# Kernel optimization log

Hardware: AMD Instinct MI355X
Metric: run time of the kernel (lower is better)

Reference implementation:

```python
"""Hybrid macaron decoder layer (Hymba-style parallel head groups).

Per layer:
  x = x + 1/2 * SwiGLU_1(RMSNorm(x))
  h = RMSNorm(x); [A | B] = split(h @ W_in)
      A: dilated sliding-window softmax attention with ALiBi, LongNet mixture of
         (window, dilation) = (128,1), (512,4), (2048,16), merged by softmax denominators
      B: chunked gated DeltaNet with short causal conv on q/k/v, per-head decay,
         output gated RMSNorm
  x = x + W_out @ concat(A_out, B_out)
  x = x + 1/2 * SwiGLU_2(RMSNorm(x))
final RMSNorm.

Inputs: x (BATCH, SEQ, D_MODEL) float32; per-layer weights stacked on a leading DEPTH axis.
Output: (BATCH, SEQ, D_MODEL).
"""
import jax
import jax.numpy as jnp
from jax import lax
import numpy as np

D_MODEL = 1024
BATCH = 4
SEQ = 4096
DEPTH = 1

ATTN_HEADS = 8
ATTN_HEAD_DIM = 64
ATTN_WIDTH = ATTN_HEADS * ATTN_HEAD_DIM
DILATED_PATTERNS = ((128, 1), (512, 4), (2048, 16))
ATTN_BLOCK = 128
DN_HEADS = 4
DN_HEAD_DIM = 128
DN_WIDTH = DN_HEADS * DN_HEAD_DIM
DN_CHUNK = 64
CONV_WIDTH = 4
MIX_WIDTH = ATTN_WIDTH + DN_WIDTH
IN_SECTIONS = (ATTN_WIDTH, ATTN_WIDTH, ATTN_WIDTH, DN_WIDTH, DN_WIDTH, DN_WIDTH, DN_HEADS, DN_HEADS, DN_WIDTH)
IN_COLS = sum(IN_SECTIONS)
D_FF = 2816
NORM_EPS = 1e-6
L2_EPS = 1e-6
INIT_NOISE = 0.02


def rms_norm(x, gain):
    xf = x.astype(jnp.float32)
    y = xf * lax.rsqrt(jnp.mean(xf * xf, axis=-1, keepdims=True) + NORM_EPS)
    return (y * gain.astype(jnp.float32)).astype(x.dtype)


def swiglu(h, w_gate, w_up, w_down):
    return (jax.nn.silu(h @ w_gate) * (h @ w_up)) @ w_down


def alibi_slopes(n_heads):
    return jnp.asarray(np.array([2.0 ** (-8.0 * (i + 1) / n_heads) for i in range(n_heads)], dtype=np.float32))


def dilated_window_attention(q, k, v, slopes, window, dilation):
    """Causal dilated sliding window: query t attends to t - j*dilation, j = 0..window/dilation.

    q, k, v: (B, S, H, Dh) float32. Keys are gathered by stride: the sequence is split into
    `dilation` residue classes, inside each a plain banded window of window/dilation steps.
    Returns normalised output (B,S,H,Dh), row max (B,S,H), softmax denominator (B,S,H).
    """
    B, S, H, Dh = q.shape
    L = S // dilation
    W = window // dilation
    nb = -(-L // ATTN_BLOCK)
    Lp = nb * ATTN_BLOCK

    def residues(t):
        return t.reshape(B, L, dilation, H, Dh).transpose(0, 2, 3, 1, 4).reshape(B * dilation, H, L, Dh)

    qr = jnp.pad(residues(q), ((0, 0), (0, 0), (0, Lp - L), (0, 0))).reshape(B * dilation, H, nb, ATTN_BLOCK, Dh)

    def band(t):
        t = jnp.pad(residues(t), ((0, 0), (0, 0), (ATTN_BLOCK, Lp - L), (0, 0)))
        t = t.reshape(B * dilation, H, nb + 1, ATTN_BLOCK, Dh)
        return jnp.concatenate([t[:, :, :-1], t[:, :, 1:]], axis=3)

    kb, vb = band(k), band(v)
    s = jnp.einsum('zhnqd,zhnkd->zhnqk', qr, kb) * (Dh ** -0.5)
    qi = jnp.arange(ATTN_BLOCK)[:, None]
    kj = jnp.arange(2 * ATTN_BLOCK)[None, :]
    steps = qi + ATTN_BLOCK - kj
    key_idx = jnp.arange(nb)[:, None, None] * ATTN_BLOCK + kj - ATTN_BLOCK
    valid = (steps >= 0) & (steps <= W) & (key_idx >= 0)
    bias = -slopes[:, None, None, None] * (steps * dilation).astype(jnp.float32)
    s = jnp.where(valid, s + bias, -jnp.inf)
    m = jnp.max(s, axis=-1)
    p = jnp.exp(s - m[..., None])
    l = jnp.sum(p, axis=-1)
    o = jnp.einsum('zhnqk,zhnkd->zhnqd', p, vb) / l[..., None]

    def back(t):
        extra = t.shape[4:]
        t = t.reshape(B, dilation, H, Lp, *extra)[:, :, :, :L]
        perm = (0, 3, 1, 2) + tuple(range(4, 4 + len(extra)))
        return t.transpose(perm).reshape(B, S, H, *extra)

    return back(o), back(m), back(l)


def dilated_attention(q, k, v):
    """LongNet mixture of dilations: outputs weighted by their softmax denominators."""
    slopes = alibi_slopes(q.shape[2])
    outs, maxes, denoms = [], [], []
    for window, dilation in DILATED_PATTERNS:
        o, m, l = dilated_window_attention(q, k, v, slopes, window, dilation)
        outs.append(o)
        maxes.append(m)
        denoms.append(l)
    m_all = jnp.stack(maxes)
    wts = jnp.stack(denoms) * jnp.exp(m_all - jnp.max(m_all, axis=0, keepdims=True))
    return jnp.einsum('pbsh,pbshd->bshd', wts, jnp.stack(outs)) / jnp.sum(wts, axis=0)[..., None]


def gated_delta_rule(q, k, v, beta, g):
    """Chunked gated delta rule, S_t = a_t S_{t-1}(I - b_t k_t k_t^T) + b_t v_t k_t^T, o_t = S_t q_t.

    q, k: (B,S,H,Dk) unit-norm; v: (B,S,H,Dv); beta, g: (B,S,H), g = log a_t <= 0. All float32.
    """
    B, S, H, Dk = q.shape
    Dv = v.shape[-1]
    C = DN_CHUNK
    N = S // C

    def chunks(t):
        return jnp.moveaxis(t.reshape(B, N, C, H, *t.shape[3:]), 3, 1)

    q = chunks(q) * (Dk ** -0.5)
    k, v, beta = chunks(k), chunks(v), chunks(beta)
    g = jnp.cumsum(chunks(g), axis=-1)
    causal = jnp.tril(jnp.ones((C, C), dtype=bool))
    strict = jnp.tril(jnp.ones((C, C), dtype=bool), k=-1)
    decay = jnp.exp(jnp.where(causal, g[..., :, None] - g[..., None, :], -jnp.inf))
    k_beta = k * beta[..., None]
    a_mat = jnp.where(strict, jnp.einsum('bhnck,bhnjk->bhncj', k_beta, k) * decay, 0.0)
    eye = jnp.eye(C, dtype=q.dtype)
    rhs = jnp.concatenate([v * beta[..., None], k_beta * jnp.exp(g)[..., None]], axis=-1)
    sol = lax.linalg.triangular_solve(eye + a_mat, rhs, left_side=True, lower=True)
    u, w = sol[..., :Dv], sol[..., Dv:]
    attn_intra = jnp.where(causal, jnp.einsum('bhnck,bhnjk->bhncj', q, k) * decay, 0.0)

    def step(state, xs):
        q_n, k_n, u_n, w_n, g_n, a_n = xs
        v_new = u_n - jnp.einsum('bhck,bhkv->bhcv', w_n, state)
        o_n = (jnp.einsum('bhck,bhkv->bhcv', q_n * jnp.exp(g_n)[..., None], state)
               + jnp.einsum('bhcj,bhjv->bhcv', a_n, v_new))
        g_last = g_n[..., -1]
        k_dec = k_n * jnp.exp(g_last[..., None] - g_n)[..., None]
        state = state * jnp.exp(g_last)[..., None, None] + jnp.einsum('bhck,bhcv->bhkv', k_dec, v_new)
        return state, o_n

    xs = tuple(jnp.moveaxis(t, 2, 0) for t in (q, k, u, w, g, attn_intra))
    state0 = jnp.zeros((B, H, Dk, Dv), q.dtype)
    _, o = lax.scan(step, state0, xs)
    return o.transpose(1, 0, 3, 2, 4).reshape(B, S, H, Dv)


def hybrid_mixer(h, w_in, conv_w, a_log, dt_bias, dn_norm, w_out):
    """h: (B,S,D) normalised input -> (B,S,D) mixed output."""
    B, S, _ = h.shape
    f32 = jnp.float32
    split_points = np.cumsum(IN_SECTIONS)[:-1].tolist()
    aq, ak, av, dq, dk, dv, beta_raw, decay_raw, gate = jnp.split(h @ w_in, split_points, axis=-1)

    def attn_heads(t):
        return t.reshape(B, S, ATTN_HEADS, ATTN_HEAD_DIM).astype(f32)

    attn = dilated_attention(attn_heads(aq), attn_heads(ak), attn_heads(av))
    attn = attn.reshape(B, S, ATTN_WIDTH).astype(h.dtype)

    qkv = jnp.concatenate([dq, dk, dv], axis=-1)
    qkv_pad = jnp.pad(qkv, ((0, 0), (CONV_WIDTH - 1, 0), (0, 0)))
    conv = qkv_pad[:, 0:S] * conv_w[0]
    for j in range(1, CONV_WIDTH):
        conv = conv + qkv_pad[:, j:j + S] * conv_w[j]
    dq, dk, dv = jnp.split(jax.nn.silu(conv).astype(f32), 3, axis=-1)

    def dn_heads(t):
        return t.reshape(B, S, DN_HEADS, DN_HEAD_DIM)

    def l2n(t):
        return t * lax.rsqrt(jnp.sum(t * t, axis=-1, keepdims=True) + L2_EPS)

    beta = jax.nn.sigmoid(beta_raw.astype(f32))
    g = -jnp.exp(a_log.astype(f32)) * jax.nn.softplus(decay_raw.astype(f32) + dt_bias.astype(f32))
    o = gated_delta_rule(l2n(dn_heads(dq)), l2n(dn_heads(dk)), dn_heads(dv), beta, g)
    o = (o * lax.rsqrt(jnp.mean(o * o, axis=-1, keepdims=True) + NORM_EPS) * dn_norm.astype(f32)
         * jax.nn.silu(dn_heads(gate.astype(f32))))
    dn = o.reshape(B, S, DN_WIDTH).astype(h.dtype)

    return jnp.concatenate([attn, dn], axis=-1) @ w_out


def setup_inputs(seed: int = 0) -> dict:
    key = jax.random.key(seed)
    ks = jax.random.split(key, 17)
    f32 = jnp.float32
    L = DEPTH

    def normal(k, shape, scale):
        return jax.random.normal(k, shape, f32) * scale

    def gain(k, shape):
        return 1.0 + INIT_NOISE * jax.random.normal(k, shape, f32)

    dt = jnp.exp(jax.random.uniform(ks[9], (L, DN_HEADS), f32, float(np.log(1e-3)), float(np.log(1e-1))))
    return {
        "x": normal(ks[0], (BATCH, SEQ, D_MODEL), 1.0),
        "norm_ffn1": gain(ks[1], (L, D_MODEL)),
        "ffn1_gate": normal(ks[2], (L, D_MODEL, D_FF), D_MODEL ** -0.5),
        "ffn1_up": normal(ks[3], (L, D_MODEL, D_FF), D_MODEL ** -0.5),
        "ffn1_down": normal(ks[4], (L, D_FF, D_MODEL), D_FF ** -0.5),
        "norm_mix": gain(ks[5], (L, D_MODEL)),
        "w_in": normal(ks[6], (L, D_MODEL, IN_COLS), D_MODEL ** -0.5),
        "conv_w": normal(ks[7], (L, CONV_WIDTH, 3 * DN_WIDTH), CONV_WIDTH ** -0.5),
        "a_log": jnp.log(jax.random.uniform(ks[8], (L, DN_HEADS), f32, 1.0, 16.0)),
        "dt_bias": dt + jnp.log(-jnp.expm1(-dt)),
        "dn_norm": gain(ks[10], (L, DN_HEAD_DIM)),
        "w_out": normal(ks[11], (L, MIX_WIDTH, D_MODEL), MIX_WIDTH ** -0.5),
        "norm_ffn2": gain(ks[12], (L, D_MODEL)),
        "ffn2_gate": normal(ks[13], (L, D_MODEL, D_FF), D_MODEL ** -0.5),
        "ffn2_up": normal(ks[14], (L, D_MODEL, D_FF), D_MODEL ** -0.5),
        "ffn2_down": normal(ks[15], (L, D_FF, D_MODEL), D_FF ** -0.5),
        "norm_final": gain(ks[16], (D_MODEL,)),
    }


def reference(x, norm_ffn1, ffn1_gate, ffn1_up, ffn1_down, norm_mix, w_in, conv_w, a_log, dt_bias,
              dn_norm, w_out, norm_ffn2, ffn2_gate, ffn2_up, ffn2_down, norm_final):
    for i in range(DEPTH):
        x = x + 0.5 * swiglu(rms_norm(x, norm_ffn1[i]), ffn1_gate[i], ffn1_up[i], ffn1_down[i])
        x = x + hybrid_mixer(rms_norm(x, norm_mix[i]), w_in[i], conv_w[i], a_log[i], dt_bias[i],
                             dn_norm[i], w_out[i])
        x = x + 0.5 * swiglu(rms_norm(x, norm_ffn2[i]), ffn2_gate[i], ffn2_up[i], ffn2_down[i])
    return rms_norm(x, norm_final)
```

## Files before the change

### kernel.hip

```cpp
#include <hip/hip_runtime.h>
#include <hip/hip_cooperative_groups.h>
#include <cstdio>
#include <cstdint>
namespace cg = cooperative_groups;
namespace pg8 {
#define PG8_LAS __attribute__((address_space(3)))
typedef unsigned short bf16_t;
typedef short bf16x8 __attribute__((ext_vector_type(8)));
typedef float f32x4 __attribute__((ext_vector_type(4)));
typedef unsigned u32x4 __attribute__((ext_vector_type(4)));
constexpr int BM = 256, BK = 64, HALF = 128, HTB = HALF * BK * 2  , STAGE_BYTES = 8 * HTB, NXCD = 8, WGM = 8;

__host__ __device__ __forceinline__ int lds_byte(int r, int c) { const int st = (r >> 4) * 2 + (c >> 5), rr = r & 15, cc = c & 31, ob = rr * 64 + cc * 2; return st * 1024 + (ob ^ (((ob >> 9) & 1) << 5)); }
__host__ __device__ __forceinline__ void stage_rc(int b, int& R, int& C) { const int st = b / 1024, sb = b % 1024, swz = sb ^ (((sb >> 9) & 1) << 5); R = (st >> 1) * 16 + swz / 64; C = (st & 1) * 32 + (swz % 64) / 2; }
__host__ __device__ __forceinline__ int perm32(int rho) { const int n = rho >> 4, i = rho & 15; return 8 * (i >> 2) + 4 * n + (i & 3); }

struct Unit { int pm, pn; };
struct Gemm { const bf16_t* A; const bf16_t* Bt; int M, N, K; };

struct StaticOrder {
    int nM, nN, nwg, G, c;
    __host__ __device__ void init(int M, int N, int G_, int c_) { nM = M / BM; nN = N / BM; nwg = nM * nN; G = G_; c = c_; }
    __host__ __device__ bool next(int i, Unit& u) const {
        const long L = (long)i * G + c; if (L >= nwg) return false;
// ... 359 lines not shown
            }
            { const int j = 16 * jt + jl; const float gj = gcs[j];
#pragma unroll
              for (int e = 0; e < 4; ++e) { const int c = 16 * ct + 4 * kq + e; As[c * 65 + j] = (j < c) ? bts[c] * acc1[e] * __expf(gcs[c] - gj) : 0.f; } }
            { const int c = 16 * ct + jl; const float gc_ = gcs[c]; float pv[4];
#pragma unroll
              for (int e = 0; e < 4; ++e) { const int j = 16 * jt + 4 * kq + e; pv[e] = (j <= c) ? acc2[e] * __expf(gc_ - gcs[j]) : 0.f; }
              v2u w; w.x = cvtpk(pv[0], pv[1]); w.y = cvtpk(pv[2], pv[3]);
              *(v2u*)(Aout + c * 64 + 32 * (jt >> 1) + 8 * kq + 4 * (jt & 1)) = w; }
        }
    }
    __syncthreads();
    if (wave == 0) {
        const int bb = lane >> 4, col = lane & 15;
        float xv[16];
#pragma unroll
        for (int c = 0; c < 16; ++c) { float s = (c == col) ? 1.f : 0.f;
#pragma unroll
            for (int j = 0; j < c; ++j) s -= As[(16 * bb + c) * 65 + 16 * bb + j] * xv[j];
            xv[c] = s; }
#pragma unroll
        for (int c = 0; c < 16; ++c) Ts[(16 * bb + c) * 65 + 16 * bb + col] = xv[c];
    }
    __syncthreads();
    {
        const int pr = tid >> 8, i = (tid >> 4) & 15, jj = tid & 15, hb = 32 * pr + 16, lb = 32 * pr;
        float s = 0.f;
#pragma unroll
        for (int k = 0; k < 16; ++k) s += As[(hb + i) * 65 + lb + k] * Ts[(lb + k) * 65 + lb + jj];
        Ms[(hb + i) * 65 + lb + jj] = s;
        __syncthreads();
        float t = 0.f;
#pragma unroll
        for (int k = 0; k < 16; ++k) t += Ts[(hb + i) * 65 + hb + k] * Ms[(hb + k) * 65 + lb + jj];
        Ts[(hb + i) * 65 + lb + jj] = -t;
    }
    __syncthreads();
    {
        const int i = tid >> 4, j0 = (tid & 15) * 2;
        float s0 = 0.f, s1 = 0.f;
#pragma unroll 8
        for (int k = 0; k < 32; ++k) { const float av = As[(32 + i) * 65 + k]; s0 += av * Ts[k * 65 + j0]; s1 += av * Ts[k * 65 + j0 + 1]; }
        Ms[(32 + i) * 65 + j0] = s0; Ms[(32 + i) * 65 + j0 + 1] = s1;
        __syncthreads();
        float t0 = 0.f, t1 = 0.f;
#pragma unroll 8
        for (int k = 0; k < 32; ++k) { const float tv = Ts[(32 + i) * 65 + 32 + k]; t0 += tv * Ms[(32 + k) * 65 + j0]; t1 += tv * Ms[(32 + k) * 65 + j0 + 1]; }
        __syncthreads();
        Ts[(32 + i) * 65 + j0] = -t0; Ts[(32 + i) * 65 + j0 + 1] = -t1;
    }
    __syncthreads();
#pragma unroll
    for (int i = 0; i < 4; ++i) { const int idx2 = tid + 512 * i, r = idx2 >> 5, c = (idx2 & 31) * 2;
        *(LAS unsigned*)(L8 + PTB + r * 144 + 2 * c) = cvtpk(Ts[r * 65 + c], Ts[r * 65 + c + 1]); }
    __syncthreads();
    {
        bf16* U = (bf16*)(ws + WS_U) + (size_t)ch * 8192; bf16* W = (bf16*)(ws + WS_W) + (size_t)ch * 8192;
        const int mt = wave & 3, ntb = 4 * (wave >> 2);
        bf16x8 ta[2];
#pragma unroll
        for (int ks = 0; ks < 2; ++ks) ta[ks] = *(const LAS bf16x8*)(L8 + PTB + (16 * mt + jl) * 144 + (32 * ks + 8 * kq) * 2);
#pragma unroll
        for (int q = 0; q < 4; ++q) { const int nt = ntb + q; f32x4 acc = {0.f, 0.f, 0.f, 0.f};
#pragma unroll
            for (int ks = 0; ks < 2; ++ks) { const bf16x8 vb = *(const LAS bf16x8*)(L8 + PVB + (16 * nt + jl) * 144 + (32 * ks + 8 * kq) * 2);
                acc = __builtin_amdgcn_mfma_f32_16x16x32_bf16(ta[ks], vb, acc, 0, 0, 0); }
            v2u w; w.x = cvtpk(acc[0], acc[1]); w.y = cvtpk(acc[2], acc[3]);
            *(v2u*)(U + (16 * nt + jl) * 64 + 16 * mt + 4 * kq) = w; }
        bf16x8 ka[2];
#pragma unroll
        for (int ks = 0; ks < 2; ++ks) ka[ks] = *(const LAS bf16x8*)(L8 + PKB + (16 * wave + jl) * 144 + (32 * ks + 8 * kq) * 2);
#pragma unroll
        for (int ctile = 0; ctile < 4; ++ctile) { f32x4 acc = {0.f, 0.f, 0.f, 0.f};
#pragma unroll
            for (int ks = 0; ks < 2; ++ks) { const bf16x8 tb = *(const LAS bf16x8*)(L8 + PTB + (16 * ctile + jl) * 144 + (32 * ks + 8 * kq) * 2);
                acc = __builtin_amdgcn_mfma_f32_16x16x32_bf16(ka[ks], tb, acc, 0, 0, 0); }
            v2u w; w.x = cvtpk(-acc[0], -acc[1]); w.y = cvtpk(-acc[2], -acc[3]);
            *(v2u*)(W + (16 * ctile + jl) * 128 + 32 * (wave >> 1) + 8 * kq + 4 * (wave & 1)) = w; }
    }
    __syncthreads();
}

__device__ __forceinline__ bf16x8 pack8(const f32x4& a, const f32x4& b) { v4u w; w.x = cvtpk(a[0], a[1]); w.y = cvtpk(a[2], a[3]); w.z = cvtpk(b[0], b[1]); w.w = cvtpk(b[2], b[3]); return __builtin_bit_cast(bf16x8, w); }
constexpr int SC_W = 0, SC_QG = 17408, SC_KDT = 34816, SC_A = 53248, SC_BUF = 62464;
struct ScanRegs { v4u st[7]; v2u ut[4]; };
__device__ __forceinline__ void sc_load(ScanRegs& R, const unsigned char* ws, int chx, int tid, int ucol, int kq) {
    const size_t o8 = (size_t)chx * 8192;
    const bf16* Wg = (const bf16*)(ws + WS_W) + o8; const bf16* Qg = (const bf16*)(ws + WS_QG) + o8; const bf16* Kg = (const bf16*)(ws + WS_KD) + o8; const bf16* Ag = (const bf16*)(ws + WS_A) + (size_t)chx * 4096;
    R.st[0] = *(const v4u*)(Wg + tid * 8); R.st[1] = *(const v4u*)(Wg + 4096 + tid * 8); R.st[2] = *(const v4u*)(Qg + tid * 8); R.st[3] = *(const v4u*)(Qg + 4096 + tid * 8);
    R.st[4] = *(const v4u*)(Kg + tid * 8); R.st[5] = *(const v4u*)(Kg + 4096 + tid * 8); R.st[6] = *(const v4u*)(Ag + tid * 8);
    const bf16* Ug = (const bf16*)(ws + WS_U) + o8 + ucol * 64 + 4 * kq;
    R.ut[0] = *(const v2u*)(Ug); R.ut[1] = *(const v2u*)(Ug + 16); R.ut[2] = *(const v2u*)(Ug + 32); R.ut[3] = *(const v2u*)(Ug + 48);
}
__device__ __forceinline__ void sc_write(const ScanRegs& R, LAS unsigned char* B_, int tid) {
    const int r16 = tid >> 4, c16 = tid & 15, r8 = tid >> 3, c8 = tid & 7;
    *(LAS v4u*)(B_ + SC_W + r16 * 272 + c16 * 16) = R.st[0]; *(LAS v4u*)(B_ + SC_W + (r16 + 32) * 272 + c16 * 16) = R.st[1];
    *(LAS v4u*)(B_ + SC_QG + r16 * 272 + c16 * 16) = R.st[2]; *(LAS v4u*)(B_ + SC_QG + (r16 + 32) * 272 + c16 * 16) = R.st[3];
    *(LAS v4u*)(B_ + SC_KDT + r8 * 144 + c8 * 16) = R.st[4]; *(LAS v4u*)(B_ + SC_KDT + (r8 + 64) * 144 + c8 * 16) = R.st[5];
    *(LAS v4u*)(B_ + SC_A + r8 * 144 + c8 * 16) = R.st[6];
}
__device__ __forceinline__ void sc_step(const unsigned char* ws, LAS unsigned char* L8, bf16* MIX, int bh, int b, int h, int n, bool cw_, int tid, int jl, int kq, int cs, float egv,
                                        f32x4 (&Sacc)[8], v2u (&ut)[4], ScanRegs& RL, ScanRegs& RW) {
    if (n + 2 < 64) sc_load(RL, ws, bh * 64 + n + 2, tid, cs + jl, kq);
    const float eg = __builtin_bit_cast(float, __builtin_amdgcn_readlane(__builtin_bit_cast(int, egv), n));
    const LAS unsigned char* B = L8 + (n & 1) * SC_BUF;
    if (cw_) {
        bf16x8 sb[4];
#pragma unroll
        for (int ks = 0; ks < 4; ++ks) sb[ks] = pack8(Sacc[2 * ks], Sacc[2 * ks + 1]);
        f32x4 vn[4], oa[4];
#pragma unroll
        for (int mt = 0; mt < 4; ++mt) { vn[mt] = (f32x4){bflo(ut[mt].x), bfhi(ut[mt].x), bflo(ut[mt].y), bfhi(ut[mt].y)}; oa[mt] = (f32x4){0.f, 0.f, 0.f, 0.f}; }
#pragma unroll
        for (int mt = 0; mt < 4; ++mt)
#pragma unroll
            for (int ks = 0; ks < 4; ++ks) {
                const bf16x8 wa = *(const LAS bf16x8*)(B + SC_W + (16 * mt + jl) * 272 + (32 * ks + 8 * kq) * 2);
                const bf16x8 qa = *(const LAS bf16x8*)(B + SC_QG + (16 * mt + jl) * 272 + (32 * ks + 8 * kq) * 2);
                vn[mt] = __builtin_amdgcn_mfma_f32_16x16x32_bf16(wa, sb[ks], vn[mt], 0, 0, 0);
                oa[mt] = __builtin_amdgcn_mfma_f32_16x16x32_bf16(qa, sb[ks], oa[mt], 0, 0, 0);
            }
        bf16x8 vb[2];
        vb[0] = pack8(vn[0], vn[1]); vb[1] = pack8(vn[2], vn[3]);
#pragma unroll
        for (int T = 0; T < 8; ++T) { Sacc[T] = Sacc[T] * eg;
#pragma unroll
            for (int k2 = 0; k2 < 2; ++k2) { const bf16x8 ka = *(const LAS bf16x8*)(B + SC_KDT + (16 * T + jl) * 144 + (32 * k2 + 8 * kq) * 2);
                Sacc[T] = __builtin_amdgcn_mfma_f32_16x16x32_bf16(ka, vb[k2], Sacc[T], 0, 0, 0); } }
#pragma unroll
        for (int mt = 0; mt < 4; ++mt)
#pragma unroll
            for (int k2 = 0; k2 < 2; ++k2) { const bf16x8 aa = *(const LAS bf16x8*)(B + SC_A + (16 * mt + jl) * 144 + (32 * k2 + 8 * kq) * 2);
                oa[mt] = __builtin_amdgcn_mfma_f32_16x16x32_bf16(aa, vb[k2], oa[mt], 0, 0, 0); }
        bf16* op = MIX + (size_t)(b * SEQ + n * 64 + 4 * kq) * 1024 + 512 + h * 128 + cs + jl;
#pragma unroll
        for (int mt = 0; mt < 4; ++mt)
#pragma unroll
            for (int e = 0; e < 4; ++e) op[(size_t)(16 * mt + e) * 1024] = (bf16)f2bf(oa[mt][e]);
    }
    if (n + 1 < 64) { sc_write(RW, L8 + ((n + 1) & 1) * SC_BUF, tid);
#pragma unroll
        for (int i = 0; i < 4; ++i) ut[i] = RW.ut[i]; }
    __syncthreads();
}
__device__ __forceinline__ void dn_scan_mfma(const Args& a, LAS unsigned char* L8, int item, int tid, int lane, int wave) {
    unsigned char* ws = a.ws;
    const int bh = item >> 2, qtr = item & 3, b = bh >> 2, h = bh & 3;
    const bool cw_ = wave < 2;
    const int jl = lane & 15, kq = lane >> 4, cs = qtr * 32 + (wave & 1) * 16;
    bf16* MIX = (bf16*)(ws + WS_XN);
    const float* EG = (const float*)(ws + WS_EG);
    f32x4 Sacc[8];
#pragma unroll
    for (int T = 0; T < 8; ++T) Sacc[T] = (f32x4){0.f, 0.f, 0.f, 0.f};
    const float egv = EG[bh * 64 + lane];
    ScanRegs R0, R1; v2u ut[4];
    sc_load(R0, ws, bh * 64, tid, cs + jl, kq);
    sc_load(R1, ws, bh * 64 + 1, tid, cs + jl, kq);
    sc_write(R0, L8, tid);
#pragma unroll
    for (int i = 0; i < 4; ++i) ut[i] = R0.ut[i];
    __syncthreads();
    for (int n = 0; n < 64; n += 2) {
        sc_step(ws, L8, MIX, bh, b, h, n, cw_, tid, jl, kq, cs, egv, Sacc, ut, R0, R1);
        sc_step(ws, L8, MIX, bh, b, h, n + 1, cw_, tid, jl, kq, cs, egv, Sacc, ut, R1, R0);
    }
}

typedef float f32x16 __attribute__((ext_vector_type(16)));
typedef short s16x4 __attribute__((ext_vector_type(4)));
__device__ __forceinline__ s16x4 vtr(const LAS unsigned char* p) { return __builtin_bit_cast(s16x4, __builtin_amdgcn_ds_read_tr16_b64_v4i16((LAS s16x4*)p)); }
constexpr int KVP = 144;
constexpr int KV_BYTES = 384 * KVP;
constexpr size_t WS_ML = 173 * MiB;
__device__ __forceinline__ void attn_item(const bf16* Qh, const bf16* KVh, bf16* PROJ, float* ML, LAS unsigned char* L8, int item, int tid, int lane, int wave) {
    asm volatile("" : "+v"(lane));
    const int bh = item / 48, rem = item - bh * 48, p = rem >> 4, sub = rem & 15;
    const int b = bh >> 3, h = bh & 7;
    const int dsh = 2 * p, dil = 1 << dsh, nsh = 4 - dsh;
    const int r = sub >> nsh, qb = sub & ((1 << nsh) - 1);
    const int base = 256 * qb;
    const bf16* KVb = KVh + (size_t)(bh * 4096 + r) * 128;
#pragma unroll
    for (int i = 0; i < 12; ++i) { const int id = tid + 512 * i, row = id >> 4, ch = id & 15, idx = base - 128 + row;
        v4u kv = (v4u){0u, 0u, 0u, 0u};
        if (idx >= 0) kv = *(const v4u*)(KVb + (size_t)(dil * idx) * 128 + ch * 8);
        *(LAS v4u*)(L8 + ((ch & 8) ? KV_BYTES : 0) + row * KVP + (ch & 7) * 16) = kv; }
    const int ql = lane & 31, kh = lane >> 5;
    const int tq = r + dil * (base + 32 * wave + ql);
    const size_t tokq = (size_t)b * SEQ + tq;
    bf16x8 qf[4];
#pragma unroll
    for (int s = 0; s < 4; ++s) qf[s] = *(const bf16x8*)(Qh + ((size_t)bh * 4096 + tq) * 64 + 16 * s + 8 * kh);
    __syncthreads();
    f32x16 sc[5];
#pragma unroll
    for (int kt = 0; kt < 5; ++kt) { f32x16 acc = {};
#pragma unroll
        for (int s = 0; s < 4; ++s) { const bf16x8 kf = *(const LAS bf16x8*)(L8 + (32 * (wave + kt) + ql) * KVP + (16 * s + 8 * kh) * 2); acc = __builtin_amdgcn_mfma_f32_32x32x16_bf16(kf, qf[s], acc, 0, 0, 0); }
        sc[kt] = acc; }
    const float LOG2E = 1.4426950408889634f;
    const float c1 = 0.125f * LOG2E, c2 = exp2f(-(float)(h + 1)) * (float)dil * LOG2E;
    float mx = -INFINITY;
#pragma unroll
    for (int kt = 0; kt < 5; ++kt)
#pragma unroll
        for (int rr = 0; rr < 16; ++rr) { const int kk = (rr & 3) + 8 * (rr >> 2) + 4 * kh; const int dist = 128 + ql - 32 * kt - kk; const int kidx = base - 128 + 32 * (wave + kt) + kk;
            const bool valid = (dist >= 0) && (dist <= 128) && (kidx >= 0);
            const float v = valid ? sc[kt][rr] * c1 - c2 * (float)dist : -INFINITY; sc[kt][rr] = v; mx = fmaxf(mx, v); }
    mx = fmaxf(mx, __shfl_xor(mx, 32));
    float lsum = 0.f;
#pragma unroll
    for (int kt = 0; kt < 5; ++kt)
#pragma unroll
        for (int rr = 0; rr < 16; ++rr) { const float pv = __builtin_amdgcn_exp2f(sc[kt][rr] - mx); sc[kt][rr] = pv; lsum += pv; }
    lsum += __shfl_xor(lsum, 32);
    f32x16 o[2]; o[0] = (f32x16){}; o[1] = (f32x16){};
    const int q4 = (lane & 15) >> 2, pp = lane & 3, blk = (lane >> 4) & 1;
    const LAS unsigned char* Vb = L8 + KV_BYTES + (4 * kh + q4) * KVP + (16 * blk + 4 * pp) * 2;
#pragma unroll
    for (int kt = 0; kt < 5; ++kt)
#pragma unroll
        for (int s2 = 0; s2 < 2; ++s2) {
            v4u pw; pw.x = cvtpk(sc[kt][8 * s2 + 0], sc[kt][8 * s2 + 1]); pw.y = cvtpk(sc[kt][8 * s2 + 2], sc[kt][8 * s2 + 3]); pw.z = cvtpk(sc[kt][8 * s2 + 4], sc[kt][8 * s2 + 5]); pw.w = cvtpk(sc[kt][8 * s2 + 6], sc[kt][8 * s2 + 7]);
            const bf16x8 pb = __builtin_bit_cast(bf16x8, pw);
            const LAS unsigned char* vr = Vb + (32 * (wave + kt) + 16 * s2) * KVP;
#pragma unroll
            for (int c = 0; c < 2; ++c) { const s16x4 lo = vtr(vr + c * 64), hi = vtr(vr + 8 * KVP + c * 64);
                const bf16x8 va = (bf16x8){lo[0], lo[1], lo[2], lo[3], hi[0], hi[1], hi[2], hi[3]};
                o[c] = __builtin_amdgcn_mfma_f32_32x32x16_bf16(va, pb, o[c], 0, 0, 0); }
        }
    const float inv = 1.0f / lsum;
    bf16* dst = PROJ + tokq * P2LD + p * 512 + h * 64 + 4 * kh;
#pragma unroll
    for (int c = 0; c < 2; ++c)
#pragma unroll
        for (int g = 0; g < 4; ++g) { v2u w; w.x = cvtpk(o[c][4 * g + 0] * inv, o[c][4 * g + 1] * inv); w.y = cvtpk(o[c][4 * g + 2] * inv, o[c][4 * g + 3] * inv);
            *(v2u*)(dst + 32 * c + 8 * g) = w; }
    if (kh == 0) { float* ml = ML + ((tokq * 8 + h) * 3 + p) * 2; *(f32x2*)ml = (f32x2){mx, lsum}; }
    __syncthreads();
}

#define XB_TMO      128
#define XB_XCNT(j)  (256  + 64 * (j))
#define XB_XSUB(j)  (1280 + 64 * (j))
#define XB_XGEN(j)  (2304 + 64 * (j))
#define XB_TOP      3328
#define XB_TOPGEN   3392
#define XCD_BAR_WORDS 3456
#define XB_SPIN_CAP (1u << 18)

__device__ __forceinline__ unsigned xb_ld(unsigned* p)              { return __hip_atomic_load(p, __ATOMIC_RELAXED, __HIP_MEMORY_SCOPE_AGENT); }
__device__ __forceinline__ unsigned xb_add(unsigned* p, unsigned v) { return __hip_atomic_fetch_add(p, v, __ATOMIC_RELAXED, __HIP_MEMORY_SCOPE_AGENT); }
__device__ __forceinline__ unsigned xb_xcc_id() { return (unsigned)__builtin_amdgcn_s_getreg((3 << 11) | 20) & 0xFu; }
#define XB_SPIN(cond, bar) do { unsigned _sp = 0; while (cond) { __builtin_amdgcn_s_sleep(1); \
    if ((++_sp & 255u) == 0u) { if (xb_ld(&(bar)[XB_TMO])) break; if (_sp > XB_SPIN_CAP) { atomicAdd(&(bar)[XB_TMO], 1u); break; } } } } while (0)

struct XcdBarrier {
    unsigned* bar; unsigned x;
    volatile LAS unsigned* st;
};

__device__ __forceinline__ XcdBarrier xcd_barrier_post(unsigned* bar, volatile LAS unsigned* st) {
    XcdBarrier b; b.bar = bar; b.x = xb_xcc_id(); b.st = st;
    if (threadIdx.x == 0) (void)xb_add(&bar[XB_XCNT(b.x)], 1u);
    return b;
}
__device__ __forceinline__ void xcd_barrier_complete(unsigned* bar, unsigned x, unsigned& nloc, unsigned& nx) {
    const unsigned G = gridDim.x * gridDim.y * gridDim.z;
    unsigned sum, cnt, mine, sp = 0u;
    for (;;) {
        sum = 0u; cnt = 0u; mine = 0u;
#pragma unroll
        for (unsigned j = 0; j < 16; ++j) { const unsigned c = xb_ld(&bar[XB_XCNT(j)]); sum += c; cnt += (c > 0u) ? 1u : 0u; mine = (j == x) ? c : mine; }
        if (sum == G) break;
        __builtin_amdgcn_s_sleep(1);
        if ((++sp & 255u) == 0u) { if (xb_ld(&bar[XB_TMO])) break; if (sp > XB_SPIN_CAP) { atomicAdd(&bar[XB_TMO], 1u); break; } }
    }
    nloc = mine > 0u ? mine : 1u; nx = cnt > 0u ? cnt : 1u;
}

__device__ __forceinline__ void xcd_barrier(const XcdBarrier& b) {
    asm volatile("s_waitcnt vmcnt(0)" ::: "memory");
    __syncthreads();
    if (threadIdx.x == 0) {
        unsigned* bar = b.bar;
        __builtin_amdgcn_s_waitcnt(0);
        unsigned nloc = b.st[0], nx = b.st[1];
        if (nloc == 0u) { xcd_barrier_complete(bar, b.x, nloc, nx); b.st[0] = nloc; b.st[1] = nx; }
        const unsigned old = xb_add(&bar[XB_XSUB(b.x)], 1u);
        const unsigned gen = old / nloc;
        if (old + 1u == (gen + 1u) * nloc) {
            __builtin_amdgcn_fence(__ATOMIC_RELEASE, "agent");
            asm volatile("s_waitcnt vmcnt(0)" ::: "memory");
            const unsigned og = xb_add(&bar[XB_TOP], 1u);
            const unsigned tg = og / nx;
            if (og + 1u == (tg + 1u) * nx) xb_add(&bar[XB_TOPGEN], 1u);
            else XB_SPIN(xb_ld(&bar[XB_TOPGEN]) == tg, bar);
            __builtin_amdgcn_fence(__ATOMIC_ACQUIRE, "agent");
            xb_add(&bar[XB_XGEN(b.x)], 1u);
            asm volatile("s_waitcnt vmcnt(0)" ::: "memory");
        } else {
            XB_SPIN(xb_ld(&bar[XB_XGEN(b.x)]) == gen, bar);
            __builtin_amdgcn_fence(__ATOMIC_ACQUIRE, "agent");
            asm volatile("s_waitcnt vmcnt(0)" ::: "memory");
        }
    }
    __syncthreads();
}

__global__ void __launch_bounds__(NWAVES * 64, 2) fwd_megakernel(Args a) {
    extern __shared__ __attribute__((aligned(16))) unsigned char lds[];
    cg::grid_group grid = cg::this_grid();
    LAS unsigned char* L8 = (LAS unsigned char*)lds;
// ... 172 lines not shown
```

Before: 1.177 ms.

## Warp-specialize DeltaNet scan and software-pipeline attention LDS loads

Restructures the chunked DeltaNet scan so that two waves only compute, five waves stream the next chunks from global memory into double-buffered LDS, and one wave writes outputs staged through LDS as coalesced 64-byte rows. Previously all eight waves loaded while only two computed, and outputs went out as scattered 2-byte stores. The dilated attention kernel also gets register double-buffered K and V fragment loads with sched_barriers, plus simplified ALiBi and mask arithmetic applied only on edge tiles. This trades extra LDS footprint and more barriers per chunk for overlap of memory traffic with MFMA work.

```diff
diff --git a/kernel.hip b/kernel.hip
--- a/kernel.hip
+++ b/kernel.hip
@@ -465,89 +465,113 @@
 }
 
 __device__ __forceinline__ bf16x8 pack8(const f32x4& a, const f32x4& b) { v4u w; w.x = cvtpk(a[0], a[1]); w.y = cvtpk(a[2], a[3]); w.z = cvtpk(b[0], b[1]); w.w = cvtpk(b[2], b[3]); return __builtin_bit_cast(bf16x8, w); }
-constexpr int SC_W = 0, SC_QG = 17408, SC_KDT = 34816, SC_A = 53248, SC_BUF = 62464;
-struct ScanRegs { v4u st[7]; v2u ut[4]; };
-__device__ __forceinline__ void sc_load(ScanRegs& R, const unsigned char* ws, int chx, int tid, int ucol, int kq) {
-    const size_t o8 = (size_t)chx * 8192;
-    const bf16* Wg = (const bf16*)(ws + WS_W) + o8; const bf16* Qg = (const bf16*)(ws + WS_QG) + o8; const bf16* Kg = (const bf16*)(ws + WS_KD) + o8; const bf16* Ag = (const bf16*)(ws + WS_A) + (size_t)chx * 4096;
-    R.st[0] = *(const v4u*)(Wg + tid * 8); R.st[1] = *(const v4u*)(Wg + 4096 + tid * 8); R.st[2] = *(const v4u*)(Qg + tid * 8); R.st[3] = *(const v4u*)(Qg + 4096 + tid * 8);
-    R.st[4] = *(const v4u*)(Kg + tid * 8); R.st[5] = *(const v4u*)(Kg + 4096 + tid * 8); R.st[6] = *(const v4u*)(Ag + tid * 8);
-    const bf16* Ug = (const bf16*)(ws + WS_U) + o8 + ucol * 64 + 4 * kq;
-    R.ut[0] = *(const v2u*)(Ug); R.ut[1] = *(const v2u*)(Ug + 16); R.ut[2] = *(const v2u*)(Ug + 32); R.ut[3] = *(const v2u*)(Ug + 48);
-}
-__device__ __forceinline__ void sc_write(const ScanRegs& R, LAS unsigned char* B_, int tid) {
-    const int r16 = tid >> 4, c16 = tid & 15, r8 = tid >> 3, c8 = tid & 7;
-    *(LAS v4u*)(B_ + SC_W + r16 * 272 + c16 * 16) = R.st[0]; *(LAS v4u*)(B_ + SC_W + (r16 + 32) * 272 + c16 * 16) = R.st[1];
-    *(LAS v4u*)(B_ + SC_QG + r16 * 272 + c16 * 16) = R.st[2]; *(LAS v4u*)(B_ + SC_QG + (r16 + 32) * 272 + c16 * 16) = R.st[3];
-    *(LAS v4u*)(B_ + SC_KDT + r8 * 144 + c8 * 16) = R.st[4]; *(LAS v4u*)(B_ + SC_KDT + (r8 + 64) * 144 + c8 * 16) = R.st[5];
-    *(LAS v4u*)(B_ + SC_A + r8 * 144 + c8 * 16) = R.st[6];
-}
-__device__ __forceinline__ void sc_step(const unsigned char* ws, LAS unsigned char* L8, bf16* MIX, int bh, int b, int h, int n, bool cw_, int tid, int jl, int kq, int cs, float egv,
-                                        f32x4 (&Sacc)[8], v2u (&ut)[4], ScanRegs& RL, ScanRegs& RW) {
-    if (n + 2 < 64) sc_load(RL, ws, bh * 64 + n + 2, tid, cs + jl, kq);
+constexpr int SC_W = 0, SC_QG = 17408, SC_KDT = 34816, SC_A = 53248, SC_U = 62464, SC_BUF = 67072;
+constexpr int SC_OUT = 2 * SC_BUF;
+struct ScanRegs { v4u st[12]; };
+__device__ __forceinline__ void sc_load(ScanRegs& R, const unsigned char* ws, int chx, int st_, int qtr) {
+    asm volatile("" : "+v"(st_));
+#pragma unroll
+    for (int j = 0; j < 12; ++j) { const int id = st_ + 320 * j, arr = id >> 10, within = id & 1023;
+        const bf16* g;
+        if (id < 3584) { const size_t base = (arr == 0) ? WS_W : (arr == 1) ? WS_QG : (arr == 2) ? WS_KD : WS_A; g = (const bf16*)(ws + base) + (size_t)chx * (arr == 3 ? 4096 : 8192) + within * 8; }
+        else { const int wi = id - 3584; g = (const bf16*)(ws + WS_U) + (size_t)chx * 8192 + (qtr * 32 + (wi >> 3)) * 64 + (wi & 7) * 8; }
+        R.st[j] = *(const v4u*)g; }
+}
+__device__ __forceinline__ void sc_write(const ScanRegs& R, LAS unsigned char* B_, int st_) {
+    asm volatile("" : "+v"(st_));
+#pragma unroll
+    for (int j = 0; j < 12; ++j) { const int id = st_ + 320 * j, arr = id >> 10, within = id & 1023;
+        int off;
+        if (id < 3584) off = (arr < 2) ? ((arr == 0 ? SC_W : SC_QG) + (within >> 4) * 272 + (within & 15) * 16) : ((arr == 2 ? SC_KDT : SC_A) + (within >> 3) * 144 + (within & 7) * 16);
+        else { const int wi = id - 3584; off = SC_U + (wi >> 3) * 144 + (wi & 7) * 16; }
+        *(LAS v4u*)(B_ + off) = R.st[j]; }
+}
+#define SC_BARRIER() do { asm volatile("s_waitcnt lgkmcnt(0)" ::: "memory"); __builtin_amdgcn_s_barrier(); asm volatile("" ::: "memory"); } while (0)
+__device__ __forceinline__ void sc_step_compute(LAS unsigned char* L8, int n, int jl, int kq, int wcol, float egv, f32x4 (&Sacc)[8]) {
     const float eg = __builtin_bit_cast(float, __builtin_amdgcn_readlane(__builtin_bit_cast(int, egv), n));
     const LAS unsigned char* B = L8 + (n & 1) * SC_BUF;
-    if (cw_) {
-        bf16x8 sb[4];
-#pragma unroll
-        for (int ks = 0; ks < 4; ++ks) sb[ks] = pack8(Sacc[2 * ks], Sacc[2 * ks + 1]);
-        f32x4 vn[4], oa[4];
-#pragma unroll
-        for (int mt = 0; mt < 4; ++mt) { vn[mt] = (f32x4){bflo(ut[mt].x), bfhi(ut[mt].x), bflo(ut[mt].y), bfhi(ut[mt].y)}; oa[mt] = (f32x4){0.f, 0.f, 0.f, 0.f}; }
-#pragma unroll
-        for (int mt = 0; mt < 4; ++mt)
-#pragma unroll
-            for (int ks = 0; ks < 4; ++ks) {
-                const bf16x8 wa = *(const LAS bf16x8*)(B + SC_W + (16 * mt + jl) * 272 + (32 * ks + 8 * kq) * 2);
-                const bf16x8 qa = *(const LAS bf16x8*)(B + SC_QG + (16 * mt + jl) * 272 + (32 * ks + 8 * kq) * 2);
-                vn[mt] = __builtin_amdgcn_mfma_f32_16x16x32_bf16(wa, sb[ks], vn[mt], 0, 0, 0);
-                oa[mt] = __builtin_amdgcn_mfma_f32_16x16x32_bf16(qa, sb[ks], oa[mt], 0, 0, 0);
-            }
-        bf16x8 vb[2];
-        vb[0] = pack8(vn[0], vn[1]); vb[1] = pack8(vn[2], vn[3]);
-#pragma unroll
-        for (int T = 0; T < 8; ++T) { Sacc[T] = Sacc[T] * eg;
-#pragma unroll
-            for (int k2 = 0; k2 < 2; ++k2) { const bf16x8 ka = *(const LAS bf16x8*)(B + SC_KDT + (16 * T + jl) * 144 + (32 * k2 + 8 * kq) * 2);
-                Sacc[T] = __builtin_amdgcn_mfma_f32_16x16x32_bf16(ka, vb[k2], Sacc[T], 0, 0, 0); } }
-#pragma unroll
-        for (int mt = 0; mt < 4; ++mt)
-#pragma unroll
-            for (int k2 = 0; k2 < 2; ++k2) { const bf16x8 aa = *(const LAS bf16x8*)(B + SC_A + (16 * mt + jl) * 144 + (32 * k2 + 8 * kq) * 2);
-                oa[mt] = __builtin_amdgcn_mfma_f32_16x16x32_bf16(aa, vb[k2], oa[mt], 0, 0, 0); }
-        bf16* op = MIX + (size_t)(b * SEQ + n * 64 + 4 * kq) * 1024 + 512 + h * 128 + cs + jl;
-#pragma unroll
-        for (int mt = 0; mt < 4; ++mt)
-#pragma unroll
-            for (int e = 0; e < 4; ++e) op[(size_t)(16 * mt + e) * 1024] = (bf16)f2bf(oa[mt][e]);
-    }
-    if (n + 1 < 64) { sc_write(RW, L8 + ((n + 1) & 1) * SC_BUF, tid);
-#pragma unroll
-        for (int i = 0; i < 4; ++i) ut[i] = RW.ut[i]; }
-    __syncthreads();
+    bf16x8 sb[4];
+#pragma unroll
+    for (int ks = 0; ks < 4; ++ks) sb[ks] = pack8(Sacc[2 * ks], Sacc[2 * ks + 1]);
+    f32x4 vn[4], oa[4];
+#pragma unroll
+    for (int mt = 0; mt < 4; ++mt) { const v2u u = *(const LAS v2u*)(B + SC_U + (wcol + jl) * 144 + (16 * mt + 4 * kq) * 2);
+        vn[mt] = (f32x4){bflo(u.x), bfhi(u.x), bflo(u.y), bfhi(u.y)}; oa[mt] = (f32x4){0.f, 0.f, 0.f, 0.f}; }
+    const LAS unsigned char* pW = B + SC_W + jl * 272 + kq * 16; const LAS unsigned char* pQ = B + SC_QG + jl * 272 + kq * 16;
+    const LAS unsigned char* pK = B + SC_KDT + jl * 144 + kq * 16; const LAS unsigned char* pA = B + SC_A + jl * 144 + kq * 16;
+#define SC_LD_WQ(dst, mt) do { _Pragma("unroll") for (int ks = 0; ks < 4; ++ks) { dst[ks] = *(const LAS bf16x8*)(pW + (mt) * 16 * 272 + ks * 64); dst[4 + ks] = *(const LAS bf16x8*)(pQ + (mt) * 16 * 272 + ks * 64); } } while (0)
+#define SC_LD_K(dst, t0) do { _Pragma("unroll") for (int t = 0; t < 4; ++t) _Pragma("unroll") for (int k2 = 0; k2 < 2; ++k2) dst[2 * t + k2] = *(const LAS bf16x8*)(pK + ((t0) + t) * 16 * 144 + k2 * 64); } while (0)
+#define SC_LD_A(dst) do { _Pragma("unroll") for (int mt = 0; mt < 4; ++mt) _Pragma("unroll") for (int k2 = 0; k2 < 2; ++k2) dst[2 * mt + k2] = *(const LAS bf16x8*)(pA + mt * 16 * 144 + k2 * 64); } while (0)
+#define SC_MM_WQ(src, mt) do { _Pragma("unroll") for (int ks = 0; ks < 4; ++ks) { vn[mt] = __builtin_amdgcn_mfma_f32_16x16x32_bf16(src[ks], sb[ks], vn[mt], 0, 0, 0); oa[mt] = __builtin_amdgcn_mfma_f32_16x16x32_bf16(src[4 + ks], sb[ks], oa[mt], 0, 0, 0); } } while (0)
+#define SC_MM_K(src, t0) do { _Pragma("unroll") for (int k2 = 0; k2 < 2; ++k2) _Pragma("unroll") for (int t = 0; t < 4; ++t) Sacc[(t0) + t] = __builtin_amdgcn_mfma_f32_16x16x32_bf16(src[2 * t + k2], vb[k2], Sacc[(t0) + t], 0, 0, 0); } while (0)
+#define SC_MM_A(src) do { _Pragma("unroll") for (int k2 = 0; k2 < 2; ++k2) _Pragma("unroll") for (int mt = 0; mt < 4; ++mt) oa[mt] = __builtin_amdgcn_mfma_f32_16x16x32_bf16(src[2 * mt + k2], vb[k2], oa[mt], 0, 0, 0); } while (0)
+#define SC_SB() __builtin_amdgcn_sched_barrier(0)
+    bf16x8 fa[8], fb[8];
+    SC_LD_WQ(fa, 0); SC_LD_WQ(fb, 1); SC_SB();
+    SC_MM_WQ(fa, 0); SC_SB(); SC_LD_WQ(fa, 2); SC_SB();
+    SC_MM_WQ(fb, 1); SC_SB(); SC_LD_WQ(fb, 3); SC_SB();
+    SC_MM_WQ(fa, 2); SC_SB(); SC_LD_K(fa, 0); SC_SB();
+    SC_MM_WQ(fb, 3); SC_SB(); SC_LD_K(fb, 4); SC_SB();
+    bf16x8 vb[2];
+    vb[0] = pack8(vn[0], vn[1]); vb[1] = pack8(vn[2], vn[3]);
+#pragma unroll
+    for (int T = 0; T < 8; ++T) Sacc[T] = Sacc[T] * eg;
+    SC_SB();
+    SC_MM_K(fa, 0); SC_SB(); SC_LD_A(fa); SC_SB();
+    SC_MM_K(fb, 4); SC_SB();
+    SC_MM_A(fa);
+#undef SC_LD_WQ
+#undef SC_LD_K
+#undef SC_LD_A
+#undef SC_MM_WQ
+#undef SC_MM_K
+#undef SC_MM_A
+#undef SC_SB
+    LAS unsigned char* ob = L8 + SC_OUT + (n & 1) * 4096 + (4 * kq) * 64 + (wcol + jl) * 2;
+#pragma unroll
+    for (int mt = 0; mt < 4; ++mt)
+#pragma unroll
+        for (int e = 0; e < 4; ++e) *(LAS bf16*)(ob + (16 * mt + e) * 64) = (bf16)f2bf(oa[mt][e]);
+    SC_BARRIER();
+}
+__device__ __forceinline__ void sc_out_tile(LAS unsigned char* L8, bf16* MIX, int b, int h, int qtr, int n, int l_) {
+    const LAS unsigned char* ob = L8 + SC_OUT + (n & 1) * 4096 + l_ * 64;
+    const v4u w0 = *(const LAS v4u*)ob, w1 = *(const LAS v4u*)(ob + 16), w2 = *(const LAS v4u*)(ob + 32), w3 = *(const LAS v4u*)(ob + 48);
+    bf16* gp = MIX + (size_t)(b * SEQ + n * 64 + l_) * 1024 + 512 + h * 128 + qtr * 32;
+    *(v4u*)gp = w0; *(v4u*)(gp + 8) = w1; *(v4u*)(gp + 16) = w2; *(v4u*)(gp + 24) = w3;
 }
 __device__ __forceinline__ void dn_scan_mfma(const Args& a, LAS unsigned char* L8, int item, int tid, int lane, int wave) {
     unsigned char* ws = a.ws;
     const int bh = item >> 2, qtr = item & 3, b = bh >> 2, h = bh & 3;
-    const bool cw_ = wave < 2;
-    const int jl = lane & 15, kq = lane >> 4, cs = qtr * 32 + (wave & 1) * 16;
-    bf16* MIX = (bf16*)(ws + WS_XN);
-    const float* EG = (const float*)(ws + WS_EG);
-    f32x4 Sacc[8];
-#pragma unroll
-    for (int T = 0; T < 8; ++T) Sacc[T] = (f32x4){0.f, 0.f, 0.f, 0.f};
-    const float egv = EG[bh * 64 + lane];
-    ScanRegs R0, R1; v2u ut[4];
-    sc_load(R0, ws, bh * 64, tid, cs + jl, kq);
-    sc_load(R1, ws, bh * 64 + 1, tid, cs + jl, kq);
-    sc_write(R0, L8, tid);
-#pragma unroll
-    for (int i = 0; i < 4; ++i) ut[i] = R0.ut[i];
-    __syncthreads();
-    for (int n = 0; n < 64; n += 2) {
-        sc_step(ws, L8, MIX, bh, b, h, n, cw_, tid, jl, kq, cs, egv, Sacc, ut, R0, R1);
-        sc_step(ws, L8, MIX, bh, b, h, n + 1, cw_, tid, jl, kq, cs, egv, Sacc, ut, R1, R0);
-    }
+    if (wave < 2) {
+        const int jl = lane & 15, kq = lane >> 4;
+        f32x4 Sacc[8];
+#pragma unroll
+        for (int T = 0; T < 8; ++T) Sacc[T] = (f32x4){0.f, 0.f, 0.f, 0.f};
+        const float egv = ((const float*)(ws + WS_EG))[bh * 64 + lane];
+        asm volatile("s_waitcnt vmcnt(0)" ::: "memory");
+        SC_BARRIER();
+        for (int n = 0; n < 64; ++n) sc_step_compute(L8, n, jl, kq, wave * 16, egv, Sacc);
+    } else if (wave < 7) {
+        ScanRegs R0, R1; const int st_ = tid - 128;
+        sc_load(R0, ws, bh * 64, st_, qtr); sc_write(R0, L8, st_);
+        sc_load(R0, ws, bh * 64 + 1, st_, qtr); sc_load(R1, ws, bh * 64 + 2, st_, qtr);
+        SC_BARRIER();
+        for (int n = 0; n < 64; n += 2) {
+            sc_write(R0, L8 + SC_BUF, st_);
+            if (n + 3 < 64) sc_load(R0, ws, bh * 64 + n + 3, st_, qtr);
+            SC_BARRIER();
+            if (n + 2 < 64) sc_write(R1, L8, st_);
+            if (n + 4 < 64) sc_load(R1, ws, bh * 64 + n + 4, st_, qtr);
+            SC_BARRIER();
+        }
+    } else {
+        bf16* MIX = (bf16*)(ws + WS_XN);
+        SC_BARRIER();
+        for (int n = 0; n < 64; ++n) { if (n > 0) sc_out_tile(L8, MIX, b, h, qtr, n - 1, lane); SC_BARRIER(); }
+        sc_out_tile(L8, MIX, b, h, qtr, 63, lane);
+    }
+    __syncthreads();
 }
 
 typedef float f32x16 __attribute__((ext_vector_type(16)));
@@ -577,20 +601,46 @@
     for (int s = 0; s < 4; ++s) qf[s] = *(const bf16x8*)(Qh + ((size_t)bh * 4096 + tq) * 64 + 16 * s + 8 * kh);
     __syncthreads();
     f32x16 sc[5];
-#pragma unroll
-    for (int kt = 0; kt < 5; ++kt) { f32x16 acc = {};
-#pragma unroll
-        for (int s = 0; s < 4; ++s) { const bf16x8 kf = *(const LAS bf16x8*)(L8 + (32 * (wave + kt) + ql) * KVP + (16 * s + 8 * kh) * 2); acc = __builtin_amdgcn_mfma_f32_32x32x16_bf16(kf, qf[s], acc, 0, 0, 0); }
-        sc[kt] = acc; }
+    {
+        const LAS unsigned char* Kp = L8 + (32 * wave + ql) * KVP + kh * 16;
+        bf16x8 kf[2][4];
+#pragma unroll
+        for (int s = 0; s < 4; ++s) kf[0][s] = *(const LAS bf16x8*)(Kp + s * 32);
+#pragma unroll
+        for (int kt = 0; kt < 5; ++kt) {
+            if (kt + 1 < 5) {
+#pragma unroll
+                for (int s = 0; s < 4; ++s) kf[(kt + 1) & 1][s] = *(const LAS bf16x8*)(Kp + (kt + 1) * 32 * KVP + s * 32); }
+            __builtin_amdgcn_sched_barrier(0);
+            f32x16 acc = {};
+#pragma unroll
+            for (int s = 0; s < 4; ++s) acc = __builtin_amdgcn_mfma_f32_32x32x16_bf16(kf[kt & 1][s], qf[s], acc, 0, 0, 0);
+            sc[kt] = acc;
+            __builtin_amdgcn_sched_barrier(0);
+        }
+    }
     const float LOG2E = 1.4426950408889634f;
     const float c1 = 0.125f * LOG2E, c2 = exp2f(-(float)(h + 1)) * (float)dil * LOG2E;
+    const float Al = -c2 * (float)(128 + ql - 4 * kh);
     float mx = -INFINITY;
 #pragma unroll
     for (int kt = 0; kt < 5; ++kt)
 #pragma unroll
-        for (int rr = 0; rr < 16; ++rr) { const int kk = (rr & 3) + 8 * (rr >> 2) + 4 * kh; const int dist = 128 + ql - 32 * kt - kk; const int kidx = base - 128 + 32 * (wave + kt) + kk;
-            const bool valid = (dist >= 0) && (dist <= 128) && (kidx >= 0);
-            const float v = valid ? sc[kt][rr] * c1 - c2 * (float)dist : -INFINITY; sc[kt][rr] = v; mx = fmaxf(mx, v); }
+        for (int rr = 0; rr < 16; ++rr) { const int kc = (rr & 3) + 8 * (rr >> 2);
+            float v = fmaf(sc[kt][rr], c1, fmaf(c2, (float)(32 * kt + kc), Al));
+            if (kt == 0) v = (kc + 4 * kh >= ql) ? v : -INFINITY;
+            if (kt == 4) v = (kc + 4 * kh <= ql) ? v : -INFINITY;
+            sc[kt][rr] = v; }
+    if (base == 0) {
+#pragma unroll
+        for (int kt = 0; kt < 4; ++kt)
+#pragma unroll
+            for (int rr = 0; rr < 16; ++rr) { const int kidx = -128 + 32 * (wave + kt) + (rr & 3) + 8 * (rr >> 2) + 4 * kh; sc[kt][rr] = (kidx >= 0) ? sc[kt][rr] : -INFINITY; }
+    }
+#pragma unroll
+    for (int kt = 0; kt < 5; ++kt)
+#pragma unroll
+        for (int rr = 0; rr < 16; ++rr) mx = fmaxf(mx, sc[kt][rr]);
     mx = fmaxf(mx, __shfl_xor(mx, 32));
     float lsum = 0.f;
 #pragma unroll
@@ -599,20 +649,26 @@
         for (int rr = 0; rr < 16; ++rr) { const float pv = __builtin_amdgcn_exp2f(sc[kt][rr] - mx); sc[kt][rr] = pv; lsum += pv; }
     lsum += __shfl_xor(lsum, 32);
     f32x16 o[2]; o[0] = (f32x16){}; o[1] = (f32x16){};
-    const int q4 = (lane & 15) >> 2, pp = lane & 3, blk = (lane >> 4) & 1;
-    const LAS unsigned char* Vb = L8 + KV_BYTES + (4 * kh + q4) * KVP + (16 * blk + 4 * pp) * 2;
-#pragma unroll
-    for (int kt = 0; kt < 5; ++kt)
-#pragma unroll
-        for (int s2 = 0; s2 < 2; ++s2) {
+    {
+        const int q4 = (lane & 15) >> 2, pp = lane & 3, blk = (lane >> 4) & 1;
+        const LAS unsigned char* Vb = L8 + KV_BYTES + (32 * wave + 4 * kh + q4) * KVP + (16 * blk + 4 * pp) * 2;
+        s16x4 vf[3][4];
+#define AT_LDV(set, step) do { const LAS unsigned char* vr_ = Vb + (16 * (step)) * KVP; vf[set][0] = vtr(vr_); vf[set][1] = vtr(vr_ + 8 * KVP); vf[set][2] = vtr(vr_ + 64); vf[set][3] = vtr(vr_ + 8 * KVP + 64); } while (0)
+        AT_LDV(0, 0); AT_LDV(1, 1);
+#pragma unroll
+        for (int st = 0; st < 10; ++st) {
+            if (st + 2 < 10) AT_LDV((st + 2) % 3, st + 2);
+            __builtin_amdgcn_sched_barrier(0);
+            const int kt = st >> 1, s2 = st & 1;
             v4u pw; pw.x = cvtpk(sc[kt][8 * s2 + 0], sc[kt][8 * s2 + 1]); pw.y = cvtpk(sc[kt][8 * s2 + 2], sc[kt][8 * s2 + 3]); pw.z = cvtpk(sc[kt][8 * s2 + 4], sc[kt][8 * s2 + 5]); pw.w = cvtpk(sc[kt][8 * s2 + 6], sc[kt][8 * s2 + 7]);
             const bf16x8 pb = __builtin_bit_cast(bf16x8, pw);
-            const LAS unsigned char* vr = Vb + (32 * (wave + kt) + 16 * s2) * KVP;
-#pragma unroll
-            for (int c = 0; c < 2; ++c) { const s16x4 lo = vtr(vr + c * 64), hi = vtr(vr + 8 * KVP + c * 64);
-                const bf16x8 va = (bf16x8){lo[0], lo[1], lo[2], lo[3], hi[0], hi[1], hi[2], hi[3]};
-                o[c] = __builtin_amdgcn_mfma_f32_32x32x16_bf16(va, pb, o[c], 0, 0, 0); }
-        }
+            const s16x4 l0 = vf[st % 3][0], h0 = vf[st % 3][1], l1 = vf[st % 3][2], h1 = vf[st % 3][3];
+            o[0] = __builtin_amdgcn_mfma_f32_32x32x16_bf16((bf16x8){l0[0], l0[1], l0[2], l0[3], h0[0], h0[1], h0[2], h0[3]}, pb, o[0], 0, 0, 0);
+            o[1] = __builtin_amdgcn_mfma_f32_32x32x16_bf16((bf16x8){l1[0], l1[1], l1[2], l1[3], h1[0], h1[1], h1[2], h1[3]}, pb, o[1], 0, 0, 0);
+            __builtin_amdgcn_sched_barrier(0);
+        }
+#undef AT_LDV
+    }
     const float inv = 1.0f / lsum;
     bf16* dst = PROJ + tokq * P2LD + p * 512 + h * 64 + 4 * kh;
 #pragma unroll
```

Measured after the change: 1.169 ms. About the same (-0.6%).
